# Kernel tuning notes

Hardware: AMD Instinct MI355X
Metric: run time of the kernel (lower is better)

Reference implementation:

```python
import math
import jax
import jax.numpy as jnp
from jax import lax
import numpy as np

D_MODEL = 1024
BATCH = 8
SEQ = 4096
DEPTH = 2

CTX_LEN = 256
GRID_W = 64
ROPE_BASE = 10000.0
F32 = jnp.float32
NEG_INF = -1e30
LN_EPS = 1e-6

HY_W = 256
HY_ORDER = 2
HY_DIRS = 2
HY_EMB = 33
HY_FFN = 64
HY_MIN_DECAY = math.log(1e-2) / 1.5
HY_MAX_DECAY = math.log(1e-2) / 0.3

SWA_HEADS = 4
SWA_KV = 2
SWA_HD = 64
SWA_WIN = 128
SWA_BLOCK = 128

RW_HEADS = 4
RW_HD = 64
RW_W = RW_HEADS * RW_HD
RW_DECAY_R = 64
RW_AAA_R = 64
RW_GATE_R = 128
RW_GN_EPS = 64e-5

DF_HEADS = 4
DF_HD = 32
DF_VD = 2 * DF_HD
DF_W = DF_HEADS * DF_VD
DF_BLOCK = 128

N_BRANCH = 4
BR_W = 256
D_FF = 2816
DN_ALPHA = (2 * DEPTH) ** 0.25
DN_BETA = (8 * DEPTH) ** -0.25

SWA_SIZES = (SWA_HEADS * SWA_HD, SWA_KV * SWA_HD, SWA_KV * SWA_HD)
RW_SIZES = (RW_W, RW_W, RW_W, RW_DECAY_R, RW_DECAY_R, RW_AAA_R, RW_GATE_R, RW_GATE_R)
DF_SIZES = (DF_W, DF_W, DF_W)
IN_SIZES = (3 * HY_W, sum(SWA_SIZES), sum(RW_SIZES), sum(DF_SIZES), N_BRANCH * D_MODEL)
IN_COLS = sum(IN_SIZES)


def split_at(t, sizes):
    return jnp.split(t, np.cumsum(sizes)[:-1].tolist(), axis=-1)


def layer_norm(x, g=None, b=None):
    xf = x.astype(F32)
    mu = jnp.mean(xf, -1, keepdims=True)
    var = jnp.mean(jnp.square(xf - mu), -1, keepdims=True)
    y = (xf - mu) * lax.rsqrt(var + LN_EPS)
    if g is not None:
        y = y * g + b
    return y.astype(x.dtype)


def modulate(x, shift, scale):
    return layer_norm(x) * (1 + scale) + shift


def dwconv3(x, w, b):
    xp = jnp.pad(x, ((0, 0), (1, 1), (0, 0)))
    return xp[:, :-2] * w[0] + x * w[1] + xp[:, 2:] * w[2] + b


def axial_rope(x):
    L, d = x.shape[1], x.shape[-1]
    rows = L // GRID_W
    row = jnp.repeat(jnp.arange(rows), GRID_W)
    col = jnp.tile(jnp.arange(GRID_W), rows)
    nf = d // 4
    inv = ROPE_BASE ** (-jnp.arange(nf, dtype=F32) / nf)
    bshape = (L,) + (1,) * (x.ndim - 3) + (nf,)
    xf = x.astype(F32)
    out = []
    for half, pos in enumerate((row, col)):
        ang = (pos.astype(F32)[:, None] * inv[None, :]).reshape(bshape)
        cos, sin = jnp.cos(ang), jnp.sin(ang)
        xh = xf[..., half * 2 * nf:(half + 1) * 2 * nf]
        x1, x2 = xh[..., :nf], xh[..., nf:]
        out += [x1 * cos - x2 * sin, x1 * sin + x2 * cos]
    return jnp.concatenate(out, -1).astype(x.dtype)


def sink_softmax(logit_list, sink_b):
    lead = logit_list[0].shape[:-1]
    z = jnp.concatenate([t.astype(F32) for t in logit_list]
                        + [jnp.broadcast_to(sink_b.astype(F32), lead + (1,))], -1)
    return jax.nn.softmax(z, -1)[..., :-1]


def hyena_spectrum(L, w1, b1, w2, b2, w3, freq):
    t = jnp.linspace(0.0, 1.0, L, dtype=F32)[:, None]
    bands = (HY_EMB - 1) // 2
    w = 2.0 * math.pi * jnp.arange(L, dtype=F32) / L
    fb = jnp.linspace(1e-4, bands - 1, bands, dtype=F32)
    ang = w[:, None] * fb[None, :]
    z = jnp.concatenate([t, jnp.cos(ang), -jnp.sin(ang)], -1)
    fr = freq.astype(F32)
    hdn = jnp.sin(fr * (z @ w1.astype(F32) + b1.astype(F32)))
    hdn = jnp.sin(fr * (hdn @ w2.astype(F32) + b2.astype(F32)))
    filt = (hdn @ w3.astype(F32)).reshape(L, HY_ORDER, HY_DIRS, HY_W)
    deltas = jnp.abs(jnp.linspace(HY_MIN_DECAY, HY_MAX_DECAY, HY_W, dtype=F32))
    filt = filt * jnp.exp(-t * deltas[None, :])[:, None, None, :]
    filt = filt / jnp.sum(jnp.abs(filt), axis=(0, 2), keepdims=True)
    fwd, bwd = filt[:, :, 0], filt[:, :, 1]
    kern = jnp.concatenate([fwd, jnp.zeros_like(fwd[:1]), bwd[:0:-1]], axis=0)
    return jnp.fft.rfft(kern, axis=0)


def fft_longconv(z, kf, bias):
    L = z.shape[1]
    zf = jnp.fft.rfft(z.astype(F32), n=2 * L, axis=1)
    y = jnp.fft.irfft(zf * kf[None], n=2 * L, axis=1)[:, :L]
    return (y + z * bias).astype(z.dtype)


def hyena_mix(p, conv_w, conv_b, kf, bias):
    v, x1, x2 = jnp.split(dwconv3(p, conv_w, conv_b), 3, -1)
    zz = x1 * fft_longconv(v, kf[:, 0], bias[0])
    return x2 * fft_longconv(zz, kf[:, 1], bias[1])


def hyena_branch(p, pc, need_ctx, conv_w, conv_b, fw1, fb1, fw2, fb2, fw3, ffreq, bias):
    kf = hyena_spectrum(p.shape[1], fw1, fb1, fw2, fb2, fw3, ffreq)
    y = hyena_mix(p, conv_w, conv_b, kf, bias)
    yc = None
    if need_ctx:
        kfc = hyena_spectrum(pc.shape[1], fw1, fb1, fw2, fb2, fw3, ffreq)
        yc = hyena_mix(pc, conv_w, conv_b, kfc, bias)
    return y, yc


def swa_latent(q, k, v, kc, vc, sink):
    B, L = q.shape[:2]
    nb = L // SWA_BLOCK
    G = SWA_HEADS // SWA_KV
    scale = SWA_HD ** -0.5
    qb = q.reshape(B, nb, SWA_BLOCK, SWA_KV, G, SWA_HD)

    def band(t):
        tp = jnp.pad(t, ((0, 0), (SWA_BLOCK, SWA_BLOCK), (0, 0), (0, 0)))
        tp = tp.reshape(B, nb + 2, SWA_BLOCK, SWA_KV, SWA_HD)
        return jnp.concatenate([tp[:, :-2], tp[:, 1:-1], tp[:, 2:]], axis=2)

    kb, vb = band(k), band(v)
    s_loc = jnp.einsum('bnqkgd,bnskd->bnkgqs', qb, kb).astype(F32) * scale
    s_ctx = jnp.einsum('bnqkgd,bckd->bnkgqc', qb, kc).astype(F32) * scale
    blk = jnp.arange(nb)[:, None, None]
    qpos = blk * SWA_BLOCK + jnp.arange(SWA_BLOCK)[None, :, None]
    kpos = (blk - 1) * SWA_BLOCK + jnp.arange(3 * SWA_BLOCK)[None, None, :]
    valid = (jnp.abs(kpos - qpos) <= SWA_WIN) & (kpos >= 0) & (kpos < L)
    s_loc = jnp.where(valid[None, :, None, None], s_loc, NEG_INF)
    p = sink_softmax([s_loc, s_ctx], sink.reshape(SWA_KV, G)[:, :, None, None])
    nl = 3 * SWA_BLOCK
    o = (jnp.einsum('bnkgqs,bnskd->bnqkgd', p[..., :nl].astype(v.dtype), vb)
         + jnp.einsum('bnkgqc,bckd->bnqkgd', p[..., nl:].astype(v.dtype), vc))
    return o.reshape(B, L, SWA_HEADS * SWA_HD)


def swa_context(qc, kc, vc, sink):
    B, C = qc.shape[:2]
    G = SWA_HEADS // SWA_KV
    qg = qc.reshape(B, C, SWA_KV, G, SWA_HD)
    s = jnp.einsum('bqkgd,bckd->bkgqc', qg, kc).astype(F32) * SWA_HD ** -0.5
    p = sink_softmax([s], sink.reshape(SWA_KV, G)[:, :, None, None])
    o = jnp.einsum('bkgqc,bckd->bqkgd', p.astype(vc.dtype), vc)
    return o.reshape(B, C, SWA_HEADS * SWA_HD)


def swa_branch(p, pc, need_ctx, sink):
    B, L = p.shape[:2]
    C = pc.shape[1]
    q, k, v = split_at(p, SWA_SIZES)
    qc, kc, vc = split_at(pc, SWA_SIZES)
    q = axial_rope(q.reshape(B, L, SWA_HEADS, SWA_HD))
    k = axial_rope(k.reshape(B, L, SWA_KV, SWA_HD))
    v = v.reshape(B, L, SWA_KV, SWA_HD)
    kc = kc.reshape(B, C, SWA_KV, SWA_HD)
    vc = vc.reshape(B, C, SWA_KV, SWA_HD)
    y = swa_latent(q, k, v, kc, vc, sink)
    yc = swa_context(qc.reshape(B, C, SWA_HEADS, SWA_HD), kc, vc, sink) if need_ctx else None
    return y, yc


def rwkv_streams(p, mu, w0, w2, a0, a2, g2, k_k, k_a):
    B, L = p.shape[:2]
    pp = jnp.pad(p, ((0, 0), (1, 1), (0, 0)))
    p = p + (0.5 * (pp[:, :-2] + pp[:, 2:]) - p) * mu
    r, k, v, wd_f, wd_b, ad, gd_f, gd_b = split_at(p, RW_SIZES)

    def heads(t):
        return t.reshape(B, L, RW_HEADS, RW_HD)

    def decay(wd, w0d, w2d):
        wlog = -jax.nn.softplus(-(w0d + jnp.tanh(wd) @ w2d)) - 0.5
        return jnp.exp(-jnp.exp(wlog.astype(F32)))

    a = jax.nn.sigmoid(a0 + ad @ a2)
    kk = heads(k * k_k).astype(F32)
    kk = kk / jnp.maximum(jnp.sqrt(jnp.sum(kk * kk, -1, keepdims=True)), 1e-12)
    k = k * (1 + (a - 1) * k_a)
    g_f = jax.nn.sigmoid(gd_f) @ g2[0]
    g_b = jax.nn.sigmoid(gd_b) @ g2[1]
    return (heads(r), heads(k), heads(v), kk, heads(a),
            heads(decay(wd_f, w0[0], w2[0])), heads(decay(wd_b, w0[1], w2[1])),
            heads(g_f), heads(g_b))


def rwkv_scan(state0, r, dec, k, v, kk, a, reverse, emit):
    xs = tuple(jnp.moveaxis(t.astype(F32), 1, 0) for t in (r, dec, k, v, kk, a))

    def step(S, inp):
        r_t, w_t, k_t, v_t, kk_t, a_t = inp
        sa = jnp.einsum('bhvk,bhk->bhv', S, -kk_t)
        S = (S * w_t[:, :, None, :] + sa[..., None] * (kk_t * a_t)[:, :, None, :]
             + v_t[..., None] * k_t[:, :, None, :])
        return S, (jnp.einsum('bhvk,bhk->bhv', S, r_t) if emit else None)

    S, out = lax.scan(step, state0, xs, reverse=reverse)
    return S, (jnp.moveaxis(out, 0, 1) if emit else None)


def rwkv_out(o_f, o_b, r, k, v, g_f, g_b, r_k, lnx_g, lnx_b):
    B, L = r.shape[:2]
    gam = lnx_g.reshape(RW_HEADS, RW_HD)
    bet = lnx_b.reshape(RW_HEADS, RW_HD)

    def gn(o):
        mu = jnp.mean(o, -1, keepdims=True)
        var = jnp.mean(jnp.square(o - mu), -1, keepdims=True)
        return (o - mu) * lax.rsqrt(var + RW_GN_EPS) * gam + bet

    bonus = jnp.sum(r * k * r_k, -1, keepdims=True) * v
    y = (gn(o_f) + bonus) * g_f + (gn(o_b) + bonus) * g_b
    return y.reshape(B, L, RW_W).astype(v.dtype)


def rwkv_branch(p, pc, need_ctx, mu, w0, w2, a0, a2, g2, k_k, k_a, r_k, lnx_g, lnx_b):
    r, k, v, kk, a, d_f, d_b, g_f, g_b = rwkv_streams(p, mu, w0, w2, a0, a2, g2, k_k, k_a)
    rc, kc, vc, kkc, ac, dc_f, dc_b, gc_f, gc_b = rwkv_streams(pc, mu, w0, w2, a0, a2, g2, k_k, k_a)
    S0 = jnp.zeros((p.shape[0], RW_HEADS, RW_HD, RW_HD), F32)
    Sf, oc_f = rwkv_scan(S0, rc, dc_f, kc, vc, kkc, ac, False, need_ctx)
    Sb, oc_b = rwkv_scan(S0, rc, dc_b, kc, vc, kkc, ac, True, need_ctx)
    _, o_f = rwkv_scan(Sf, r, d_f, k, v, kk, a, False, True)
# ... rest of the reference not shown
```

## Files before the change

### kernel.hip

```cpp
#include <hip/hip_runtime.h>
#include <hip/hip_cooperative_groups.h>
#include <cstdio>
#include <cstdint>
namespace cg = cooperative_groups;

#define DI __device__ __forceinline__
typedef unsigned short bf16_t;
typedef short bf16x8 __attribute__((ext_vector_type(8)));
typedef float f32x4 __attribute__((ext_vector_type(4)));

constexpr int D = 1024, NB = 8, SL = 4096, CL = 256;
constexpr int ML = NB * SL, MC = NB * CL, MT = ML + MC;
constexpr int KEYS = SL + CL;
constexpr int NTHR = 512;
constexpr float DN_ALPHA = 1.41421356237f;
constexpr size_t UNIT = (size_t)MT * 512;

constexpr size_t WB_IN = 0;
constexpr size_t WB_GATE = WB_IN + (size_t)3328 * 1024 * 2;
constexpr size_t WB_BR = WB_GATE + (size_t)4096 * 1024 * 2;
constexpr size_t WB_OUT = WB_BR + (size_t)4 * 1024 * 256 * 2;
constexpr size_t WB_UP = WB_OUT + (size_t)1024 * 1024 * 2;
constexpr size_t WB_DOWN = WB_UP + (size_t)5632 * 1024 * 2;
constexpr size_t WB_END = WB_DOWN + (size_t)1024 * 2816 * 2;
constexpr size_t OFF_KF = WB_END;
constexpr size_t OFF_HC = OFF_KF + (size_t)512 * 8192 * 8;
constexpr size_t OFF_MISC = OFF_HC + (size_t)MC * D * 4;
constexpr size_t MISC_MOD = OFF_MISC;
constexpr size_t MISC_TW = MISC_MOD + (size_t)2 * 9 * 6144 * 4;
constexpr size_t MISC_RAWC = MISC_TW + 4096 * 8;
constexpr size_t MISC_GCTX = MISC_RAWC + (size_t)256 * 1024 * 4;
constexpr size_t MISC_RWW = MISC_GCTX + (size_t)512 * 512 * 4;
constexpr size_t RWW_F = MISC_RWW, RWW_B = RWW_F + 256 * 64 * 2, RWW_A = RWW_B + 256 * 64 * 2, RWW_GF = RWW_A + 256 * 64 * 2, RWW_GB = RWW_GF + 256 * 128 * 2;
constexpr size_t OFF_R = OFF_MISC + (size_t)4 * 1024 * 1024;
constexpr size_t MISC_BAR = OFF_R - 256;
constexpr size_t MISC_ZERO = OFF_R - 512;
static_assert(RWW_GB + 256 * 128 * 2 <= MISC_ZERO, "misc overflow");
constexpr size_t R_YHY = OFF_R, R_YSW = OFF_R + UNIT, R_YDF = OFF_R + 2 * UNIT;
constexpr size_t R_PHY = OFF_R + 3 * UNIT;
constexpr size_t R_PSW = OFF_R + 6 * UNIT;
constexpr size_t R_VTSW = R_PSW + (size_t)MT * 384 * 2;
constexpr size_t R_PDF = OFF_R + 8 * UNIT;
constexpr size_t R_VTDF = OFF_R + 10 * UNIT;
constexpr size_t R_PRW = OFF_R + 11 * UNIT;
constexpr size_t R_STR = R_PRW + (size_t)MT * 1216 * 2;
constexpr size_t R_G = R_STR + 7 * UNIT;
constexpr size_t R_END = R_G + 2 * UNIT;
constexpr size_t R_RAWF = OFF_R;
constexpr size_t R_OF = R_PHY, R_OB = R_PHY + UNIT;
constexpr size_t R_URE = R_PSW;
constexpr size_t R_YRW = R_VTDF;
constexpr size_t R_ACC = R_PRW;
constexpr size_t R_U = R_STR;
constexpr size_t R_HID = OFF_R;
static_assert(R_END <= (size_t)512 * 1024 * 1024, "ws overflow");
static_assert((size_t)MT * 2816 * 2 <= 11 * UNIT, "hid");

constexpr int SMEM_BYTES = 144 * 1024;

struct Params {
  const float* in[43];
  float* out;
  char* ws;
};

DI int my_tid() { int t = (int)__builtin_amdgcn_workitem_id_x(); asm volatile("" : "+v"(t)); return t; }
DI unsigned f2bf(float f) { unsigned u = __float_as_uint(f); u += 0x7fffu + ((u >> 16) & 1u); return u >> 16; }
DI float bf2f(unsigned h) { return __uint_as_float(h << 16); }
typedef __bf16 bf16v2_t __attribute__((ext_vector_type(2)));
typedef float f32v2_t __attribute__((ext_vector_type(2)));
DI unsigned pack2(float lo, float hi) { f32v2_t v = {lo, hi}; bf16v2_t b = __builtin_convertvector(v, bf16v2_t); return __builtin_bit_cast(unsigned, b); }

DI float bflo(unsigned w) { return __uint_as_float(w << 16); }
DI float bfhi(unsigned w) { return __uint_as_float(w & 0xffff0000u); }
DI float sigmoidf_(float x) { return 1.f / (1.f + __expf(-x)); }
DI float siluf_(float x) { return x / (1.f + __expf(-x)); }
DI float wave_sum(float v) {
#pragma unroll
  for (int o = 32; o >= 1; o >>= 1) v += __shfl_xor(v, o);
  return v;
}
template <int CTRL> DI float dpp_mov(float v) {
  return __int_as_float(__builtin_amdgcn_update_dpp(0, __float_as_int(v), CTRL, 0xf, 0xf, false));
}
DI float sum16(float v) {
  v += dpp_mov<0xB1>(v);
  v += dpp_mov<0x4E>(v);
  v += dpp_mov<0x141>(v);
  v += dpp_mov<0x140>(v);
  return v;
}
DI void lds_barrier() { asm volatile("s_waitcnt lgkmcnt(0)" ::: "memory"); __builtin_amdgcn_s_barrier(); asm volatile("" ::: "memory"); }
DI uint4 sel4(bool z, uint4 v) { return make_uint4(z ? 0u : v.x, z ? 0u : v.y, z ? 0u : v.z, z ? 0u : v.w); }
DI int mod_idx(int row) { return row < ML ? (row >> 12) : 8; }

template <int NTW, bool DEEP, class RowFn>
DI void gemm_main(f32x4 (&acc)[4][NTW], const bf16_t* __restrict__ A, int lda, RowFn rowfn,
                  const bf16_t* __restrict__ Bt, int ldb, int K, char* smem) {
  constexpr int BN = NTW * 32;
  constexpr int A_BYTES = 256 * 128, B_BYTES = BN * 128, STAGE = A_BYTES + B_BYTES;
  constexpr int NBL = BN / 64;
  const int tid = my_tid(), lane = tid & 63, wid = tid >> 6, wm = wid >> 1, wn = wid & 1, g = lane >> 4, r16 = lane & 15;
  const int chunk = tid & 7, lrow = tid >> 3;
  long a0 = rowfn(lrow), a1 = rowfn(lrow + 64), a2 = rowfn(lrow + 128), a3 = rowfn(lrow + 192);
  const long c0 = a0 < 0 ? 0 : a0, c1 = a1 < 0 ? 0 : a1, c2 = a2 < 0 ? 0 : a2, c3 = a3 < 0 ? 0 : a3;
  const bf16_t* Bp = Bt + (long)lrow * ldb + chunk * 8;
  const bf16_t* Ap0 = A + c0 * lda + chunk * 8; const bf16_t* Ap1 = A + c1 * lda + chunk * 8;
  const bf16_t* Ap2 = A + c2 * lda + chunk * 8; const bf16_t* Ap3 = A + c3 * lda + chunk * 8;
  struct Regs { uint4 a0, a1, a2, a3, b0, b1; };
  Regs R0, R1;
  R0.b1 = make_uint4(0, 0, 0, 0); R1.b1 = make_uint4(0, 0, 0, 0);
  auto GLOAD = [&](Regs& R, int k0) {
    R.a0 = *(const uint4*)(Ap0 + k0); R.a1 = *(const uint4*)(Ap1 + k0);
    R.a2 = *(const uint4*)(Ap2 + k0); R.a3 = *(const uint4*)(Ap3 + k0);
    R.b0 = *(const uint4*)(Bp + k0);
    if constexpr (NBL > 1) R.b1 = *(const uint4*)(Bp + (long)64 * ldb + k0);
  };
  auto SSTORE = [&](const Regs& R, int st) {
    char* base = smem + st * STAGE + lrow * 128 + ((chunk ^ (lrow & 7)) << 4);
    *(uint4*)(base) = sel4(a0 < 0, R.a0); *(uint4*)(base + 64 * 128) = sel4(a1 < 0, R.a1);
    *(uint4*)(base + 128 * 128) = sel4(a2 < 0, R.a2); *(uint4*)(base + 192 * 128) = sel4(a3 < 0, R.a3);
    *(uint4*)(base + A_BYTES) = R.b0;
    if constexpr (NBL > 1) *(uint4*)(base + A_BYTES + 64 * 128) = R.b1;
  };
  auto COMPUTE = [&](int st) {
    const char* As = smem + st * STAGE + (wm * 64 + r16) * 128;
    const char* Bs = smem + st * STAGE + A_BYTES + (wn * (NTW * 16) + r16) * 128;
#pragma unroll
    for (int kk = 0; kk < 2; ++kk) {
      const int sw = ((kk * 4 + g) ^ (r16 & 7)) << 4;
      bf16x8 af[4], bfr[NTW];
#pragma unroll
      for (int mt = 0; mt < 4; ++mt) af[mt] = *(const bf16x8*)(As + mt * 16 * 128 + sw);
#pragma unroll
      for (int nt = 0; nt < NTW; ++nt) bfr[nt] = *(const bf16x8*)(Bs + nt * 16 * 128 + sw);
#pragma unroll
      for (int mt = 0; mt < 4; ++mt)
#pragma unroll
        for (int nt = 0; nt < NTW; ++nt)
          acc[mt][nt] = __builtin_amdgcn_mfma_f32_16x16x32_bf16(af[mt], bfr[nt], acc[mt][nt], 0, 0, 0);
    }
// ... 938 lines not shown
    f32x2 st0 = {0.f, 0.f}, st1 = {0.f, 0.f}, st2 = {0.f, 0.f}, st3 = {0.f, 0.f};
    const int rsub = lane >> 3, ks = lane & 7;
    const int lrow = (wid & 3) * 8 + rsub;
    const int vrow = rg * 32 + lrow;
    struct Step { f32x2 r[4], k[4], kk[4], b[4], w[4]; float v; };
    auto LOADSTEP = [&](Step& x, const char* B, int s) {
#pragma unroll
      for (int hh = 0; hh < 2; ++hh) {
        const float4 r = *(const float4*)(B + (0 * T + s) * 256 + ks * 32 + hh * 16);
        const float4 k = *(const float4*)(B + (1 * T + s) * 256 + ks * 32 + hh * 16);
        const float4 kk = *(const float4*)(B + (3 * T + s) * 256 + ks * 32 + hh * 16);
        const float4 bb = *(const float4*)(B + (4 * T + s) * 256 + ks * 32 + hh * 16);
        const float4 w = *(const float4*)(B + (5 * T + s) * 256 + ks * 32 + hh * 16);
        x.r[2 * hh] = (f32x2){r.x, r.y}; x.r[2 * hh + 1] = (f32x2){r.z, r.w};
        x.k[2 * hh] = (f32x2){k.x, k.y}; x.k[2 * hh + 1] = (f32x2){k.z, k.w};
        x.kk[2 * hh] = (f32x2){kk.x, kk.y}; x.kk[2 * hh + 1] = (f32x2){kk.z, kk.w};
        x.b[2 * hh] = (f32x2){bb.x, bb.y}; x.b[2 * hh + 1] = (f32x2){bb.z, bb.w};
        x.w[2 * hh] = (f32x2){w.x, w.y}; x.w[2 * hh + 1] = (f32x2){w.z, w.w};
      }
      x.v = *(const float*)(B + (2 * T + s) * 256 + vrow * 4);
    };
    for (int ci = 0; ci < NCH; ++ci) {
      if (ci + 1 < NCH) { SC_GLOAD(ci + 1); }
      if (ci > 0) FLUSH(ci - 1);
      if (wid < 4) {
        const char* B = smem + (ci & 1) * 49152;
        bf16_t* ob = (bf16_t*)(smem + 98304 + (ci & 1) * 2048);
        Step nx; LOADSTEP(nx, B, 0);
#pragma unroll 2
        for (int s = 0; s < T; ++s) {
          const Step c = nx;
          LOADSTEP(nx, B, (s + 1 < T) ? s + 1 : s);
          f32x2 pa = st0 * c.kk[0] + st1 * c.kk[1];
          f32x2 pb = st2 * c.kk[2] + st3 * c.kk[3];
          pa = pa + pb;
          float sa = -(pa.x + pa.y);
          sa = sum8(sa);
          const f32x2 sa2 = {sa, sa}; const f32x2 v2 = {c.v, c.v};
          st0 = st0 * c.w[0] + sa2 * c.b[0] + v2 * c.k[0];
          st1 = st1 * c.w[1] + sa2 * c.b[1] + v2 * c.k[1];
          st2 = st2 * c.w[2] + sa2 * c.b[2] + v2 * c.k[2];
          st3 = st3 * c.w[3] + sa2 * c.b[3] + v2 * c.k[3];
          f32x2 oa = st0 * c.r[0] + st1 * c.r[1];
          f32x2 ob2 = st2 * c.r[2] + st3 * c.r[3];
          oa = oa + ob2;
          float o = sum8(oa.x + oa.y);
          if (ks == 0) ob[s * 32 + lrow] = (bf16_t)f2bf(o);
        }
      }
      if (ci + 1 < NCH) { SC_SSTORE((ci + 1) & 1); }
      __syncthreads();
    }
    FLUSH(NCH - 1);
  }
}

template <bool DIFF>
DI void attn_unit(const Params& p, int l, int b, int h, int qrow0, int qpos0, int kb_lo, int kb_hi, int kc_lo, char* smem) {
  const int tid = my_tid(), lane = tid & 63, wid = tid >> 6, g = lane >> 4, r16 = lane & 15;
  const bf16_t* QK = (const bf16_t*)(p.ws + (DIFF ? R_PDF : R_PSW));
  const int ldq = DIFF ? 512 : 384;
  const int qc0 = h * 64;
  const int kc0 = 256 + (DIFF ? h * 64 : (h >> 1) * 64);
  const bf16_t* VT = DIFF ? (const bf16_t*)(p.ws + R_VTDF) + ((size_t)b * 256 + h * 64) * KEYS
                          : (const bf16_t*)(p.ws + R_VTSW) + ((size_t)b * 128 + (h >> 1) * 64) * KEYS;
  const int nblk = (kb_hi - kb_lo) + (68 - kc_lo);
  const float sc = (DIFF ? 0.17677669529663687f : 0.125f) * 1.4426950408889634f;
  bf16x8 qf[2];
  {
    const bf16_t* qp = QK + (size_t)(qrow0 + wid * 16 + r16) * ldq + qc0 + g * 8;
    qf[0] = *(const bf16x8*)(qp); qf[1] = *(const bf16x8*)(qp + 32);
  }
  constexpr int NC = DIFF ? 2 : 1;
  float m[NC], lsum[NC];
  f32x4 O[NC][4];
#pragma unroll
  for (int c = 0; c < NC; ++c) {
    if (DIFF) { m[c] = -1e30f; lsum[c] = 0.f; }
    else { m[c] = p.in[16][l * 4 + h] * 1.4426950408889634f; lsum[c] = (g == 0) ? 1.f : 0.f; }
#pragma unroll
    for (int dt = 0; dt < 4; ++dt) O[c][dt] = (f32x4){0.f, 0.f, 0.f, 0.f};
  }
  const int lr = tid >> 3, lc = tid & 7;
  uint4 rk, rv;
#define AT_GLOAD(i)                                                                                   \
  do {                                                                                                \
    int kb = (i) < (kb_hi - kb_lo) ? kb_lo + (i) : kc_lo + ((i) - (kb_hi - kb_lo));                    \
    long krow = kb < 64 ? (long)b * SL + kb * 64 + lr : (long)ML + b * CL + (kb - 64) * 64 + lr;       \
    rk = *(const uint4*)(QK + krow * ldq + kc0 + lc * 8);                                             \
    rv = *(const uint4*)(VT + (size_t)lr * KEYS + kb * 64 + lc * 8);                                  \
  } while (0)
#define AT_SSTORE(buf)                                                                                \
  do {                                                                                                \
    *(uint4*)(smem + (buf) * 18432 + lr * 128 + ((lc ^ (lr & 7)) << 4)) = rk;                         \
    *(uint4*)(smem + (buf) * 18432 + 9216 + lr * 144 + lc * 16) = rv;                                 \
  } while (0)
  __syncthreads();
  AT_GLOAD(0);
  AT_SSTORE(0);
  __syncthreads();
  const int qpos = qpos0 + wid * 16 + r16;
  for (int i = 0; i < nblk; ++i) {
    if (i + 1 < nblk) AT_GLOAD(i + 1);
    const int kb = i < (kb_hi - kb_lo) ? kb_lo + i : kc_lo + (i - (kb_hi - kb_lo));
    const bool masked = (!DIFF) && (kb < 64);
    const char* Kt = smem + (i & 1) * 18432; const char* Vt = Kt + 9216;
    f32x4 S[NC][4];
#pragma unroll
    for (int kt = 0; kt < 4; ++kt) {
      bf16x8 k0 = *(const bf16x8*)(Kt + (kt * 16 + r16) * 128 + ((g ^ (r16 & 7)) << 4));
      bf16x8 k1 = *(const bf16x8*)(Kt + (kt * 16 + r16) * 128 + (((4 + g) ^ (r16 & 7)) << 4));
      if (DIFF) {
        S[0][kt] = __builtin_amdgcn_mfma_f32_16x16x32_bf16(k0, qf[0], (f32x4){0.f, 0.f, 0.f, 0.f}, 0, 0, 0);
        S[NC - 1][kt] = __builtin_amdgcn_mfma_f32_16x16x32_bf16(k1, qf[1], (f32x4){0.f, 0.f, 0.f, 0.f}, 0, 0, 0);
      } else {
        f32x4 t = __builtin_amdgcn_mfma_f32_16x16x32_bf16(k0, qf[0], (f32x4){0.f, 0.f, 0.f, 0.f}, 0, 0, 0);
        S[0][kt] = __builtin_amdgcn_mfma_f32_16x16x32_bf16(k1, qf[1], t, 0, 0, 0);
      }
    }
    bf16x8 pf[NC][2];
#pragma unroll
    for (int c = 0; c < NC; ++c) {
      float mx = -1e30f;
#pragma unroll
      for (int kt = 0; kt < 4; ++kt)
#pragma unroll
        for (int j = 0; j < 4; ++j) {
          float v = S[c][kt][j];
          if (masked) { int kpos = kb * 64 + kt * 16 + g * 4 + j; int dd = kpos - qpos; if (dd > 128 || dd < -128) v = -3e38f; S[c][kt][j] = v; }
          mx = fmaxf(mx, v);
        }
      mx *= sc;
      mx = fmaxf(mx, __shfl_xor(mx, 16)); mx = fmaxf(mx, __shfl_xor(mx, 32));
      const float mn = fmaxf(m[c], mx);
      const bool grow = mn > m[c];
      float ps = 0.f;
      unsigned pk[8];
#pragma unroll
      for (int kt = 0; kt < 4; ++kt) {
        float e0 = __builtin_amdgcn_exp2f(fmaf(S[c][kt][0], sc, -mn)), e1 = __builtin_amdgcn_exp2f(fmaf(S[c][kt][1], sc, -mn));
        float e2 = __builtin_amdgcn_exp2f(fmaf(S[c][kt][2], sc, -mn)), e3 = __builtin_amdgcn_exp2f(fmaf(S[c][kt][3], sc, -mn));
        ps += (e0 + e1) + (e2 + e3);
        pk[kt * 2] = pack2(e0, e1); pk[kt * 2 + 1] = pack2(e2, e3);
      }
      if (__builtin_amdgcn_ballot_w64(grow) != 0ull) {
        const float alpha = __builtin_amdgcn_exp2f(m[c] - mn);
        m[c] = mn;
        lsum[c] *= alpha;
#pragma unroll
        for (int dt = 0; dt < 4; ++dt) { O[c][dt][0] *= alpha; O[c][dt][1] *= alpha; O[c][dt][2] *= alpha; O[c][dt][3] *= alpha; }
      }
      lsum[c] += ps;
      union { unsigned u[4]; bf16x8 v; } cv;
      cv.u[0] = pk[0]; cv.u[1] = pk[1]; cv.u[2] = pk[2]; cv.u[3] = pk[3]; pf[c][0] = cv.v;
      cv.u[0] = pk[4]; cv.u[1] = pk[5]; cv.u[2] = pk[6]; cv.u[3] = pk[7]; pf[c][1] = cv.v;
    }
#pragma unroll
    for (int dt = 0; dt < 4; ++dt)
#pragma unroll
      for (int s2 = 0; s2 < 2; ++s2) {
        union { uint2 u[2]; bf16x8 v; } vf;
        vf.u[0] = *(const uint2*)(Vt + (dt * 16 + r16) * 144 + (2 * s2) * 32 + g * 8);
        vf.u[1] = *(const uint2*)(Vt + (dt * 16 + r16) * 144 + (2 * s2 + 1) * 32 + g * 8);
#pragma unroll
        for (int c = 0; c < NC; ++c) O[c][dt] = __builtin_amdgcn_mfma_f32_16x16x32_bf16(vf.v, pf[c][s2], O[c][dt], 0, 0, 0);
      }
    if (i + 1 < nblk) AT_SSTORE((i + 1) & 1);
    __syncthreads();
  }
#undef AT_GLOAD
#undef AT_SSTORE
  float linv[NC];
#pragma unroll
  for (int c = 0; c < NC; ++c) { float t = lsum[c]; t += __shfl_xor(t, 16); t += __shfl_xor(t, 32); linv[c] = 1.f / t; }
  const size_t orow = (size_t)(qrow0 + wid * 16 + r16);
  if (!DIFF) {
    bf16_t* Y = (bf16_t*)(p.ws + R_YSW);
#pragma unroll
    for (int dt = 0; dt < 4; ++dt) {
      uint2 o; o.x = pack2(O[0][dt][0] * linv[0], O[0][dt][1] * linv[0]); o.y = pack2(O[0][dt][2] * linv[0], O[0][dt][3] * linv[0]);
      *(uint2*)(Y + orow * 256 + h * 64 + dt * 16 + g * 4) = o;
    }
  } else {
    const float lam_init = 0.8f - 0.6f * __expf(-0.3f * (float)l);
    float d1 = 0.f, d2 = 0.f;
    if (lane < 32) { d1 = p.in[28][l * 32 + lane] * p.in[29][l * 32 + lane]; d2 = p.in[30][l * 32 + lane] * p.in[31][l * 32 + lane]; }
    d1 = wave_sum(d1); d2 = wave_sum(d2);
    const float lam = expf(d1) - expf(d2) + lam_init;
    float ov[4][4]; float ss = 0.f;
#pragma unroll
    for (int dt = 0; dt < 4; ++dt)
#pragma unroll
      for (int j = 0; j < 4; ++j) { float v = O[0][dt][j] * linv[0] - lam * O[NC - 1][dt][j] * linv[NC - 1]; ov[dt][j] = v; ss += v * v; }
    ss += __shfl_xor(ss, 16); ss += __shfl_xor(ss, 32);
    const float rms = rsqrtf(ss * (1.f / 64.f) + 1e-5f) * (1.f - lam_init);
    const float* sg = p.in[32] + l * 64;
    bf16_t* Y = (bf16_t*)(p.ws + R_YDF);
#pragma unroll
    for (int dt = 0; dt < 4; ++dt) {
      const int d0 = dt * 16 + g * 4;
      uint2 o; o.x = pack2(ov[dt][0] * rms * sg[d0], ov[dt][1] * rms * sg[d0 + 1]); o.y = pack2(ov[dt][2] * rms * sg[d0 + 2], ov[dt][3] * rms * sg[d0 + 3]);
      *(uint2*)(Y + orow * 256 + h * 64 + d0) = o;
    }
  }
}

DI void ph_attn(const Params& p, int l, char* smem) {
  const bool need_ctx = (l == 0);
  const int n_sw = 1024 + (need_ctx ? 64 : 0);
  const int n_df = 1024 + (need_ctx ? 64 : 0);
  unsigned* ctr = (unsigned*)(p.ws + MISC_BAR + 64 + 64 * l);
  volatile int* slot = (volatile int*)(smem + 40960);
  for (;;) {
    __syncthreads();
    if (my_tid() == 0) *slot = (int)__hip_atomic_fetch_add(ctr, 1u, __ATOMIC_RELAXED, __HIP_MEMORY_SCOPE_AGENT);
    __syncthreads();
    const int u = *slot;
    if (u >= n_sw + n_df) break;
    if (u < n_df) {
      if (u < 1024) { int b = u >> 7, h = (u >> 5) & 3, n = u & 31; attn_unit<true>(p, l, b, h, b * SL + n * 128, n * 128, 0, 64, 64, smem); }
      else { int v = u - 1024; int b = v >> 3, h = (v >> 1) & 3, n = v & 1; attn_unit<true>(p, l, b, h, ML + b * CL + n * 128, 0, 0, 0, 64, smem); }
    } else {
      int w = u - n_df;
      if (w < 1024) {
        int b = w >> 7, h = (w >> 5) & 3, n = w & 31;
        int lo = (n - 1) * 2; if (lo < 0) lo = 0; int hi = (n + 2) * 2; if (hi > 64) hi = 64;
        attn_unit<false>(p, l, b, h, b * SL + n * 128, n * 128, lo, hi, 64, smem);
      } else { int v = w - 1024; int b = v >> 3, h = (v >> 1) & 3, n = v & 1; attn_unit<false>(p, l, b, h, ML + b * CL + n * 128, 0, 0, 0, 64, smem); }
    }
  }
}

DI void ph_rwout(const Params& p, int l) {
  const int lane = my_tid() & 63, wid = my_tid() >> 6;
  const bf16_t* S = (const bf16_t*)(p.ws + R_STR); const bf16_t* Gs = (const bf16_t*)(p.ws + R_G);
  const bf16_t* OF = (const bf16_t*)(p.ws + R_OF); const bf16_t* OB = (const bf16_t*)(p.ws + R_OB);
  bf16_t* Y = (bf16_t*)(p.ws + R_YRW);
  const size_t SU = (size_t)MT * 256;
  const float4 rk = *(const float4*)(p.in[25] + (size_t)l * 256 + lane * 4);
  const float4 gam = *(const float4*)(p.in[26] + (size_t)l * 256 + lane * 4);
  const float4 bet = *(const float4*)(p.in[27] + (size_t)l * 256 + lane * 4);
  const int nrows = (l == 0) ? MT : ML;
  for (int row = blockIdx.x * 8 + wid; row < nrows; row += gridDim.x * 8) {
    const size_t o = (size_t)row * 256 + lane * 4;
    uint2 ur = *(const uint2*)(S + o), uk = *(const uint2*)(S + SU + o), uv = *(const uint2*)(S + 2 * SU + o);
    uint2 uf = *(const uint2*)(OF + o), ub = *(const uint2*)(OB + o), ugf = *(const uint2*)(Gs + o), ugb = *(const uint2*)(Gs + SU + o);
    float r[4] = {bflo(ur.x), bfhi(ur.x), bflo(ur.y), bfhi(ur.y)};
    float k[4] = {bflo(uk.x), bfhi(uk.x), bflo(uk.y), bfhi(uk.y)};
    float v[4] = {bflo(uv.x), bfhi(uv.x), bflo(uv.y), bfhi(uv.y)};
    float f[4] = {bflo(uf.x), bfhi(uf.x), bflo(uf.y), bfhi(uf.y)};
    float bb[4] = {bflo(ub.x), bfhi(ub.x), bflo(ub.y), bfhi(ub.y)};
    float gf[4] = {bflo(ugf.x), bfhi(ugf.x), bflo(ugf.y), bfhi(ugf.y)};
    float gb[4] = {bflo(ugb.x), bfhi(ugb.x), bflo(ugb.y), bfhi(ugb.y)};
    const float rkv[4] = {rk.x, rk.y, rk.z, rk.w}; const float ga[4] = {gam.x, gam.y, gam.z, gam.w}; const float be[4] = {bet.x, bet.y, bet.z, bet.w};
// ... 84 lines not shown
    const int col = ntile * 128 + wn * 64 + r16 * 4;
    const float4 gv = *(const float4*)(gt + col);
#pragma unroll
    for (int mt = 0; mt < 4; ++mt)
#pragma unroll
      for (int e = 0; e < 4; ++e) {
        const int row = mtile * 256 + wm * 64 + mt * 16 + g * 4 + e;
        const float* hs; float* hd;
        if (row < ML) { size_t o = (size_t)row * D + col; hs = hsrc_lat + o; hd = p.out + o; }
        else { size_t o = (size_t)(row - ML) * D + col; hs = hsrc_ctx + o; hd = hc + o; }
        const float4 h = *(const float4*)hs;
        float4 r;
        r.x = DN_ALPHA * h.x + gv.x * acc[mt][0][e]; r.y = DN_ALPHA * h.y + gv.y * acc[mt][1][e];
        r.z = DN_ALPHA * h.z + gv.z * acc[mt][2][e]; r.w = DN_ALPHA * h.w + gv.w * acc[mt][3][e];
        *(float4*)hd = r;
      }
  }
}

DI void ph_ffnup(const Params& p, int l, char* smem) {
  const bf16_t* U = (const bf16_t*)(p.ws + R_U);
  const bf16_t* Bt = (const bf16_t*)(p.ws + WB_UP);
  bf16_t* HID = (bf16_t*)(p.ws + R_HID);
  const float* cw = p.in[38] + (size_t)l * 3 * 5632; const float* cb = p.in[39] + (size_t)l * 5632;
  const int tid = my_tid(), lane = tid & 63, wid = tid >> 6, wm = wid >> 2, wn = wid & 3, g = lane >> 4, r16 = lane & 15;
  const int mtiles = (l == 0) ? 152 : 136;
  constexpr int TS = 528;
  for (int it = 0;; ++it) {
    int mtile, ntile;
    if (!next_tile(it, mtiles, 22, mtile, ntile)) break;
    long rowbase; int tt, len;
    if (mtile < 136) { int b = mtile / 17; tt = mtile % 17; len = SL; rowbase = (long)b * SL; }
    else { int v = mtile - 136; int b = v >> 1; tt = v & 1; len = CL; rowbase = (long)ML + b * CL; }
    f32x4 acc[8][4]; zero_acc256(acc);
    gemm_glds256(acc, U, 1024, rowbase + tt * 254 - 1, Bt + (size_t)ntile * 256 * 1024, 1024, 1024, smem);
#pragma unroll
    for (int mt = 0; mt < 8; ++mt)
#pragma unroll
      for (int e = 0; e < 4; ++e) {
        uint2 o; o.x = pack2(acc[mt][0][e], acc[mt][1][e]); o.y = pack2(acc[mt][2][e], acc[mt][3][e]);
        *(uint2*)(smem + (wm * 128 + mt * 16 + g * 4 + e) * TS + (wn * 64 + r16 * 4) * 2) = o;
      }
    __syncthreads();
    {
      const int ch = tid & 127, rgp = tid >> 7; const int ca = ntile * 128 + ch, cbx = 2816 + ca;
      const float a0 = cw[ca], a1 = cw[5632 + ca], a2 = cw[2 * 5632 + ca], ab = cb[ca];
      const float b0 = cw[cbx], b1 = cw[5632 + cbx], b2 = cw[2 * 5632 + cbx], bb = cb[cbx];
      for (int r = 1 + rgp; r <= 254; r += 4) {
        const int tok = tt * 254 - 1 + r;
        if (tok < len) {
          const char* Tr = smem + r * TS + ch * 2;
          const float pa = tok >= 1 ? bf2f(*(const bf16_t*)(Tr - TS)) : 0.f, pb_ = tok >= 1 ? bf2f(*(const bf16_t*)(Tr - TS + 256)) : 0.f;
          const float na = tok + 1 < len ? bf2f(*(const bf16_t*)(Tr + TS)) : 0.f, nb = tok + 1 < len ? bf2f(*(const bf16_t*)(Tr + TS + 256)) : 0.f;
          const float av = a0 * pa + a1 * bf2f(*(const bf16_t*)(Tr)) + a2 * na + ab;
          const float bv = b0 * pb_ + b1 * bf2f(*(const bf16_t*)(Tr + 256)) + b2 * nb + bb;
          HID[(size_t)(rowbase + tok) * 2816 + ca] = (bf16_t)f2bf(siluf_(av) * bv);
        }
      }
    }
  }
}

#ifndef REP_PREP
#define REP_PREP 1
#endif
#ifndef REP_GEMM
#define REP_GEMM 1
#endif
#ifndef REP_HY
#define REP_HY 1
#endif
#ifndef REP_RWP
#define REP_RWP 1
#endif
#ifndef REP_SCAN
#define REP_SCAN 1
#endif
#ifndef REP_ATTN
#define REP_ATTN 1
#endif
#ifndef PH_END
#define PH_END 24
#endif
DI void grid_barrier(unsigned* bar, unsigned& epoch) {
  __syncthreads();
  epoch += 1;
  if (my_tid() == 0) {
    __threadfence();
    const unsigned target = epoch * gridDim.x;
    __hip_atomic_fetch_add(bar, 1u, __ATOMIC_RELAXED, __HIP_MEMORY_SCOPE_AGENT);
    while (__hip_atomic_load(bar, __ATOMIC_RELAXED, __HIP_MEMORY_SCOPE_AGENT) < target) __builtin_amdgcn_s_sleep(1);
    __threadfence();
  }
  __syncthreads();
}
#define SYNC_OR_RET(idx) do { if ((idx) + 1 >= PH_END) return; if ((idx) == 0) grid.sync(); else grid_barrier((unsigned*)(p.ws + MISC_BAR), epoch); } while (0)
template <int l>
DI void run_layer(const Params& p, cg::grid_group& grid, char* smem, unsigned& epoch) {
  const float* mod = (const float*)(p.ws + MISC_MOD) + (size_t)l * 9 * 6144;
  float* hc = (float*)(p.ws + OFF_HC);
  const float* hl_src = (l == 0) ? p.in[0] : p.out;
  const float* hc_src = (l == 0) ? p.in[2] : hc;
  constexpr int B0 = l * 12;
  if (l == 0) {
    ph_convert(p, 0, smem);
    ph_ada(p, smem);
    hy_rawfilter(p, 0, SL, (float*)(p.ws + R_RAWF), smem);
    hy_rawfilter(p, 0, CL, (float*)(p.ws + MISC_RAWC), smem);
    SYNC_OR_RET(B0 + 0);
    ph_kf(p, 0, smem);
    ph_ln(hl_src, hc_src, nullptr, nullptr, nullptr, nullptr, (bf16_t*)p.out, mod, 0, MT);
    SYNC_OR_RET(B0 + 1);
  }
  for (int rep = 0; rep < REP_GEMM; ++rep) ph_inproj(p, l == 0 ? (const bf16_t*)p.out : (const bf16_t*)(p.ws + R_U), smem);
  SYNC_OR_RET(B0 + 2);
  for (int rep = 0; rep < REP_HY; ++rep) {
  if (blockIdx.x == 0 && my_tid() == 0) *(unsigned*)(p.ws + MISC_BAR + 64 + 64 * l) = 0u;
  ph_hyena(p, l, smem);
  if (l == 0) ph_hyena_ctx(p, l, smem);
  }
  ph_rope(p, smem);
  for (int rep = 0; rep < REP_RWP; ++rep) ph_rwprep(p, l, smem);
  SYNC_OR_RET(B0 + 3);
  for (int rep = 0; rep < REP_SCAN; ++rep) ph_scan(p, smem);
  for (int rep = 0; rep < REP_ATTN; ++rep) ph_attn(p, l, smem);
  SYNC_OR_RET(B0 + 4);
  ph_rwout(p, l);
  if (l != 0) ph_ln(hl_src, hc_src, nullptr, nullptr, nullptr, nullptr, (bf16_t*)(p.ws + R_URE), mod, 0, ML);
  SYNC_OR_RET(B0 + 5);
  for (int rep = 0; rep < REP_GEMM; ++rep) ph_merge(p, l, l == 0 ? (const bf16_t*)p.out : (const bf16_t*)(p.ws + R_URE), smem);
  SYNC_OR_RET(B0 + 6);
  ph_resgemm(p, l, (const bf16_t*)(p.ws + R_ACC), 1024, (const bf16_t*)(p.ws + WB_OUT), hl_src, hc_src, 2048, smem);
  if (l == 0) hy_rawfilter(p, 1, SL, (float*)(p.ws + R_RAWF), smem);
  SYNC_OR_RET(B0 + 7);
  ph_ln(p.out, hc, p.out, hc, p.in[35] + (size_t)l * D, p.in[36] + (size_t)l * D, (bf16_t*)(p.ws + R_U), mod, 3072, l == 0 ? MT : ML);
  if (l == 0) ph_kf(p, 1, smem);
  SYNC_OR_RET(B0 + 8);
  for (int rep = 0; rep < REP_GEMM; ++rep) ph_ffnup(p, l, smem);
  SYNC_OR_RET(B0 + 9);
  ph_resgemm(p, l, (const bf16_t*)(p.ws + R_HID), 2816, (const bf16_t*)(p.ws + WB_DOWN), p.out, hc, 5120, smem);
  SYNC_OR_RET(B0 + 10);
  if (l == 0) {
    ph_ln(p.out, hc, p.out, hc, p.in[41], p.in[42], (bf16_t*)(p.ws + R_U), mod + 9 * 6144, 0, MT);
    ph_convert(p, 1, smem);
  } else {
    ph_ln(p.out, hc, p.out, hc, p.in[41] + (size_t)l * D, p.in[42] + (size_t)l * D, nullptr, mod, 0, ML);
  }
  SYNC_OR_RET(B0 + 11);
}

__global__ void __launch_bounds__(NTHR) mega(Params p) {
  extern __shared__ __attribute__((aligned(16))) char smem[];
  cg::grid_group grid = cg::this_grid();
  unsigned epoch = 0;
  if (blockIdx.x == 0 && my_tid() == 0) *(unsigned*)(p.ws + MISC_BAR) = 0u;
  if (blockIdx.x == 0 && my_tid() < 64) *(unsigned*)(p.ws + MISC_ZERO + my_tid() * 4) = 0u;
  run_layer<0>(p, grid, smem, epoch);
  if (PH_END > 12) run_layer<1>(p, grid, smem, epoch);
}

extern "C" void kernel_launch(void* const* d_in, const int* in_sizes, int n_in, void* d_out, int out_size,
                              void* d_ws, size_t ws_size, hipStream_t stream) {
  static int grid_blocks = 0;
  if (!grid_blocks) {
    int dev = 0, cus = 0, per_cu = 0;
    (void)hipGetDevice(&dev);
    (void)hipDeviceGetAttribute(&cus, hipDeviceAttributeMultiprocessorCount, dev);
    (void)hipFuncSetAttribute((const void*)mega, hipFuncAttributeMaxDynamicSharedMemorySize, SMEM_BYTES);
    (void)hipOccupancyMaxActiveBlocksPerMultiprocessor(&per_cu, mega, NTHR, SMEM_BYTES);
    if (per_cu < 1) per_cu = 1;
    if (per_cu > 1) per_cu = 1;
    grid_blocks = cus * per_cu;
  }
  Params p{};
  for (int i = 0; i < 43; ++i) p.in[i] = (const float*)d_in[i];
  p.out = (float*)d_out; p.ws = (char*)d_ws;
  void* args[] = {&p};
  hipError_t e = hipLaunchCooperativeKernel((void*)mega, dim3(grid_blocks), dim3(NTHR), args, SMEM_BYTES, stream);
  if (e != hipSuccess) fprintf(stderr, "cooperative launch failed: %s (grid %d)\n", hipGetErrorString(e), grid_blocks);
}
```

Measured before the change: 7.857 ms.

## Use hierarchical per-XCD grid barrier and deepen attention K/V prefetch

Replaces the flat single-counter grid barrier with a two-level barrier: blocks first arrive on a per-XCD counter, then one leader per XCD arrives on a top-level counter, and generation words release waiters. This is meant to reduce atomic contention on one global word and cross-XCD traffic at each of the many phase barriers. It also adds a spin timeout fallback. Separately, the attention loop now prefetches K/V two blocks ahead in registers and uses an LDS-only barrier, to hide global load latency, at the cost of more registers and a small extra LDS allocation.

```diff
diff --git a/kernel.hip b/kernel.hip
--- a/kernel.hip
+++ b/kernel.hip
@@ -32,6 +32,7 @@
 constexpr size_t MISC_GCTX = MISC_RAWC + (size_t)256 * 1024 * 4;
 constexpr size_t MISC_RWW = MISC_GCTX + (size_t)512 * 512 * 4;
 constexpr size_t RWW_F = MISC_RWW, RWW_B = RWW_F + 256 * 64 * 2, RWW_A = RWW_B + 256 * 64 * 2, RWW_GF = RWW_A + 256 * 64 * 2, RWW_GB = RWW_GF + 256 * 128 * 2;
+constexpr size_t MISC_XBAR = OFF_MISC + (size_t)3 * 1024 * 1024;
 constexpr size_t OFF_R = OFF_MISC + (size_t)4 * 1024 * 1024;
 constexpr size_t MISC_BAR = OFF_R - 256;
 constexpr size_t MISC_ZERO = OFF_R - 512;
@@ -56,7 +57,7 @@
 static_assert(R_END <= (size_t)512 * 1024 * 1024, "ws overflow");
 static_assert((size_t)MT * 2816 * 2 <= 11 * UNIT, "hid");
 
-constexpr int SMEM_BYTES = 144 * 1024;
+constexpr int SMEM_BYTES = 144 * 1024 + 64;
 
 struct Params {
   const float* in[43];
@@ -1161,26 +1162,26 @@
     for (int dt = 0; dt < 4; ++dt) O[c][dt] = (f32x4){0.f, 0.f, 0.f, 0.f};
   }
   const int lr = tid >> 3, lc = tid & 7;
-  uint4 rk, rv;
-#define AT_GLOAD(i)                                                                                   \
-  do {                                                                                                \
-    int kb = (i) < (kb_hi - kb_lo) ? kb_lo + (i) : kc_lo + ((i) - (kb_hi - kb_lo));                    \
-    long krow = kb < 64 ? (long)b * SL + kb * 64 + lr : (long)ML + b * CL + (kb - 64) * 64 + lr;       \
-    rk = *(const uint4*)(QK + krow * ldq + kc0 + lc * 8);                                             \
-    rv = *(const uint4*)(VT + (size_t)lr * KEYS + kb * 64 + lc * 8);                                  \
-  } while (0)
-#define AT_SSTORE(buf)                                                                                \
-  do {                                                                                                \
-    *(uint4*)(smem + (buf) * 18432 + lr * 128 + ((lc ^ (lr & 7)) << 4)) = rk;                         \
-    *(uint4*)(smem + (buf) * 18432 + 9216 + lr * 144 + lc * 16) = rv;                                 \
-  } while (0)
+  uint4 rkA, rvA, rkB, rvB;
+  rkA = make_uint4(0, 0, 0, 0); rvA = rkA; rkB = rkA; rvB = rkA;
+  auto AT_GLOAD = [&](int i, uint4& rk, uint4& rv) {
+    int kb = i < (kb_hi - kb_lo) ? kb_lo + i : kc_lo + (i - (kb_hi - kb_lo));
+    long krow = kb < 64 ? (long)b * SL + kb * 64 + lr : (long)ML + b * CL + (kb - 64) * 64 + lr;
+    rk = *(const uint4*)(QK + krow * ldq + kc0 + lc * 8);
+    rv = *(const uint4*)(VT + (size_t)lr * KEYS + kb * 64 + lc * 8);
+  };
+  auto AT_SSTORE = [&](int buf, const uint4& rk, const uint4& rv) {
+    *(uint4*)(smem + buf * 18432 + lr * 128 + ((lc ^ (lr & 7)) << 4)) = rk;
+    *(uint4*)(smem + buf * 18432 + 9216 + lr * 144 + lc * 16) = rv;
+  };
   __syncthreads();
-  AT_GLOAD(0);
-  AT_SSTORE(0);
-  __syncthreads();
+  AT_GLOAD(0, rkA, rvA);
+  AT_SSTORE(0, rkA, rvA);
+  if (1 < nblk) AT_GLOAD(1, rkA, rvA);
+  if (2 < nblk) AT_GLOAD(2, rkB, rvB);
+  lds_barrier();
   const int qpos = qpos0 + wid * 16 + r16;
   for (int i = 0; i < nblk; ++i) {
-    if (i + 1 < nblk) AT_GLOAD(i + 1);
     const int kb = i < (kb_hi - kb_lo) ? kb_lo + i : kc_lo + (i - (kb_hi - kb_lo));
     const bool masked = (!DIFF) && (kb < 64);
     const char* Kt = smem + (i & 1) * 18432; const char* Vt = Kt + 9216;
@@ -1244,11 +1245,11 @@
 #pragma unroll
         for (int c = 0; c < NC; ++c) O[c][dt] = __builtin_amdgcn_mfma_f32_16x16x32_bf16(vf.v, pf[c][s2], O[c][dt], 0, 0, 0);
       }
-    if (i + 1 < nblk) AT_SSTORE((i + 1) & 1);
-    __syncthreads();
-  }
-#undef AT_GLOAD
-#undef AT_SSTORE
+    if (i + 1 < nblk) AT_SSTORE((i + 1) & 1, rkA, rvA);
+    rkA = rkB; rvA = rvB;
+    if (i + 3 < nblk) AT_GLOAD(i + 3, rkB, rvB);
+    lds_barrier();
+  }
   float linv[NC];
 #pragma unroll
   for (int c = 0; c < NC; ++c) { float t = lsum[c]; t += __shfl_xor(t, 16); t += __shfl_xor(t, 32); linv[c] = 1.f / t; }
@@ -1499,19 +1500,61 @@
 #ifndef PH_END
 #define PH_END 24
 #endif
-DI void grid_barrier(unsigned* bar, unsigned& epoch) {
+#define XB_TMO      128
+#define XB_XCNT(j)  (256  + 64 * (j))
+#define XB_XSUB(j)  (1280 + 64 * (j))
+#define XB_XGEN(j)  (2304 + 64 * (j))
+#define XB_TOP      3328
+#define XB_TOPGEN   3392
+#define XCD_BAR_WORDS 3456
+#define XB_SPIN_CAP (1u << 22)
+DI unsigned xb_ld(unsigned* p) { return __hip_atomic_load(p, __ATOMIC_RELAXED, __HIP_MEMORY_SCOPE_AGENT); }
+DI unsigned xb_add(unsigned* p, unsigned v) { return __hip_atomic_fetch_add(p, v, __ATOMIC_RELAXED, __HIP_MEMORY_SCOPE_AGENT); }
+DI unsigned xb_xcc_id() { return (unsigned)__builtin_amdgcn_s_getreg((3 << 11) | 20) & 0xFu; }
+#define XB_SPIN(cond, bar) do { unsigned _sp = 0; while (cond) { __builtin_amdgcn_s_sleep(1); \
+    if ((++_sp & 255u) == 0u) { if (xb_ld(&(bar)[XB_TMO])) break; if (_sp > XB_SPIN_CAP) { atomicAdd(&(bar)[XB_TMO], 1u); break; } } } } while (0)
+DI void xcd_barrier_complete(unsigned* bar, unsigned x, unsigned& nloc, unsigned& nx) {
+  const unsigned G = gridDim.x;
+  unsigned sum, cnt, mine, sp = 0u;
+  for (;;) {
+    sum = 0u; cnt = 0u; mine = 0u;
+#pragma unroll
+    for (unsigned j = 0; j < 16; ++j) { const unsigned c = xb_ld(&bar[XB_XCNT(j)]); sum += c; cnt += (c > 0u) ? 1u : 0u; mine = (j == x) ? c : mine; }
+    if (sum == G) break;
+    __builtin_amdgcn_s_sleep(1);
+    if ((++sp & 255u) == 0u) { if (xb_ld(&bar[XB_TMO])) break; if (sp > XB_SPIN_CAP) { atomicAdd(&bar[XB_TMO], 1u); break; } }
+  }
+  nloc = mine > 0u ? mine : 1u; nx = cnt > 0u ? cnt : 1u;
+}
+DI void grid_barrier(unsigned* bar, volatile unsigned* st) {
+  asm volatile("s_waitcnt vmcnt(0)" ::: "memory");
   __syncthreads();
-  epoch += 1;
   if (my_tid() == 0) {
-    __threadfence();
-    const unsigned target = epoch * gridDim.x;
-    __hip_atomic_fetch_add(bar, 1u, __ATOMIC_RELAXED, __HIP_MEMORY_SCOPE_AGENT);
-    while (__hip_atomic_load(bar, __ATOMIC_RELAXED, __HIP_MEMORY_SCOPE_AGENT) < target) __builtin_amdgcn_s_sleep(1);
-    __threadfence();
+    const unsigned x = xb_xcc_id();
+    __builtin_amdgcn_s_waitcnt(0);
+    unsigned nloc = st[0], nx = st[1];
+    if (nloc == 0u) { xcd_barrier_complete(bar, x, nloc, nx); st[0] = nloc; st[1] = nx; }
+    const unsigned old = xb_add(&bar[XB_XSUB(x)], 1u);
+    const unsigned gen = old / nloc;
+    if (old + 1u == (gen + 1u) * nloc) {
+      __builtin_amdgcn_fence(__ATOMIC_RELEASE, "agent");
+      asm volatile("s_waitcnt vmcnt(0)" ::: "memory");
+      const unsigned og = xb_add(&bar[XB_TOP], 1u);
+      const unsigned tg = og / nx;
+      if (og + 1u == (tg + 1u) * nx) xb_add(&bar[XB_TOPGEN], 1u);
+      else XB_SPIN(xb_ld(&bar[XB_TOPGEN]) == tg, bar);
+      __builtin_amdgcn_fence(__ATOMIC_ACQUIRE, "agent");
+      xb_add(&bar[XB_XGEN(x)], 1u);
+      asm volatile("s_waitcnt vmcnt(0)" ::: "memory");
+    } else {
+      XB_SPIN(xb_ld(&bar[XB_XGEN(x)]) == gen, bar);
+      __builtin_amdgcn_fence(__ATOMIC_ACQUIRE, "agent");
+      asm volatile("s_waitcnt vmcnt(0)" ::: "memory");
+    }
   }
   __syncthreads();
 }
-#define SYNC_OR_RET(idx) do { if ((idx) + 1 >= PH_END) return; if ((idx) == 0) grid.sync(); else grid_barrier((unsigned*)(p.ws + MISC_BAR), epoch); } while (0)
+#define SYNC_OR_RET(idx) do { if ((idx) + 1 >= PH_END) return; if ((idx) == 0) { grid.sync(); if (my_tid() == 0) (void)xb_add(&((unsigned*)(p.ws + MISC_XBAR))[XB_XCNT(xb_xcc_id())], 1u); } else grid_barrier((unsigned*)(p.ws + MISC_XBAR), (volatile unsigned*)(smem + 144 * 1024)); } while (0)
 template <int l>
 DI void run_layer(const Params& p, cg::grid_group& grid, char* smem, unsigned& epoch) {
   const float* mod = (const float*)(p.ws + MISC_MOD) + (size_t)l * 9 * 6144;
@@ -1570,7 +1613,8 @@
   extern __shared__ __attribute__((aligned(16))) char smem[];
   cg::grid_group grid = cg::this_grid();
   unsigned epoch = 0;
-  if (blockIdx.x == 0 && my_tid() == 0) *(unsigned*)(p.ws + MISC_BAR) = 0u;
+  if (blockIdx.x == 0) for (int i = my_tid(); i < XCD_BAR_WORDS; i += NTHR) ((unsigned*)(p.ws + MISC_XBAR))[i] = 0u;
+  if (my_tid() < 2) ((volatile unsigned*)(smem + 144 * 1024))[my_tid()] = 0u;
   if (blockIdx.x == 0 && my_tid() < 64) *(unsigned*)(p.ws + MISC_ZERO + my_tid() * 4) = 0u;
   run_layer<0>(p, grid, smem, epoch);
   if (PH_END > 12) run_layer<1>(p, grid, smem, epoch);
```

New measurement: 7.639 ms. -2.8%, faster.
